# Performance work log

Measured on AMD Instinct MI355X. Metric: run time of the kernel, lower is better.

Reference implementation:

```python
import jax, jax.numpy as jnp
from jax import lax

D_MODEL = 1024
BATCH = 8
SEQ = 2048
DEPTH = 4

GRID_W = 64
CTX_LEN = 256
HEAD_DIM = 64
MIX_HALF = D_MODEL // 2
N_Q_HEADS = MIX_HALF // HEAD_DIM
KV_GROUP = 4
N_KV_HEADS = N_Q_HEADS // KV_GROUP
WINDOW = 128
ATTN_BLOCK = 128
AX_DIM = HEAD_DIM // 2
ROPE_BASE = 10000.0
POOL_WIDTH = MIX_HALF
POOL_WINDOWS = (2, 4, 8, 16)
N_POOL_GROUPS = len(POOL_WINDOWS)
POOL_GROUP = POOL_WIDTH // N_POOL_GROUPS
CONV_WIDTH = 31
MLP_HIDDEN = 4 * D_MODEL
Q_WIDTH = N_Q_HEADS * HEAD_DIM
KV_WIDTH = N_KV_HEADS * HEAD_DIM
IN_WIDTH = POOL_WIDTH + Q_WIDTH + 2 * KV_WIDTH
N_EVEN = (DEPTH + 1) // 2
N_ODD = DEPTH // 2
NORM_EPS = 1e-6
NEG_LOGIT = -1e30


def rms_norm(z, g):
    zf = z.astype(jnp.float32)
    zf = zf * lax.rsqrt(jnp.mean(zf * zf, axis=-1, keepdims=True) + NORM_EPS)
    return (zf * g.astype(jnp.float32)).astype(z.dtype)


def modulate(z, shift, scale):
    return z * (1 + scale) + shift


def rope_angles(S):
    rows = S // GRID_W
    row = jnp.broadcast_to(jnp.arange(rows, dtype=jnp.int32)[:, None], (rows, GRID_W)).reshape(S)
    col = jnp.broadcast_to(jnp.arange(GRID_W, dtype=jnp.int32)[None, :], (rows, GRID_W)).reshape(S)
    inv = ROPE_BASE ** (-jnp.arange(0, AX_DIM, 2, dtype=jnp.float32) / AX_DIM)
    return row.astype(jnp.float32)[:, None] * inv, col.astype(jnp.float32)[:, None] * inv


def rotate_axis(z, ang):
    cos = jnp.cos(ang)[:, None, :]
    sin = jnp.sin(ang)[:, None, :]
    z1, z2 = jnp.split(z, 2, axis=-1)
    return jnp.concatenate([z1 * cos - z2 * sin, z2 * cos + z1 * sin], axis=-1)


def axial_rope(z, ang_r, ang_c):
    zf = z.astype(jnp.float32)
    out = jnp.concatenate([rotate_axis(zf[..., :AX_DIM], ang_r), rotate_axis(zf[..., AX_DIM:], ang_c)], axis=-1)
    return out.astype(z.dtype)


def multiscale_pool(u, pool_w, pool_scale):
    B, S, _ = u.shape
    ug = u.astype(jnp.float32).reshape(B, S, N_POOL_GROUPS, POOL_GROUP)
    cs = jnp.concatenate([jnp.zeros((B, 1, N_POOL_GROUPS, POOL_GROUP), jnp.float32),
                          jnp.cumsum(ug, axis=1)], axis=1)
    t = jnp.arange(S)
    means = []
    for g, w in enumerate(POOL_WINDOWS):
        lo = jnp.clip(t - w // 2, 0, S)
        hi = jnp.clip(t + w - w // 2, 0, S)
        cnt = (hi - lo).astype(jnp.float32)[None, :, None]
        csg = cs[:, :, g]
        means.append((jnp.take(csg, hi, axis=1) - jnp.take(csg, lo, axis=1)) / cnt)
    pooled = jnp.stack(means, axis=2)
    d = (pooled - ug).astype(u.dtype)
    y = jnp.einsum('bsgc,gcd->bsgd', d, pool_w).reshape(B, S, POOL_WIDTH)
    return y * pool_scale


def window_attention(q, k, v, kc, vc, sink):
    B, S = q.shape[0], q.shape[1]
    L = kc.shape[1]
    nb = S // ATTN_BLOCK
    scale = HEAD_DIM ** -0.5
    qb = q.reshape(B, nb, ATTN_BLOCK, N_KV_HEADS, KV_GROUP, HEAD_DIM)
    pad = ((0, 0), (ATTN_BLOCK, ATTN_BLOCK), (0, 0), (0, 0))
    kp = jnp.pad(k, pad).reshape(B, nb + 2, ATTN_BLOCK, N_KV_HEADS, HEAD_DIM)
    vp = jnp.pad(v, pad).reshape(B, nb + 2, ATTN_BLOCK, N_KV_HEADS, HEAD_DIM)
    kw = jnp.concatenate([kp[:, :-2], kp[:, 1:-1], kp[:, 2:]], axis=2)
    vw = jnp.concatenate([vp[:, :-2], vp[:, 1:-1], vp[:, 2:]], axis=2)
    s_band = jnp.einsum('bnqkgd,bnjkd->bnkgqj', qb, kw).astype(jnp.float32) * scale
    qpos = (jnp.arange(nb) * ATTN_BLOCK)[:, None, None] + jnp.arange(ATTN_BLOCK)[None, :, None]
    kpos = (jnp.arange(nb) * ATTN_BLOCK - ATTN_BLOCK)[:, None, None] + jnp.arange(3 * ATTN_BLOCK)[None, None, :]
    valid = (jnp.abs(kpos - qpos) <= WINDOW) & (kpos >= 0) & (kpos < S)
    s_band = jnp.where(valid[None, :, None, None], s_band, NEG_LOGIT)
    s_ctx = jnp.einsum('bnqkgd,blkd->bnkgql', qb, kc).astype(jnp.float32) * scale
    s_sink = jnp.broadcast_to(sink.astype(jnp.float32).reshape(1, 1, N_KV_HEADS, KV_GROUP, 1, 1),
                              s_ctx.shape[:-1] + (1,))
    p = jax.nn.softmax(jnp.concatenate([s_sink, s_ctx, s_band], axis=-1), axis=-1)
    p_ctx = p[..., 1:1 + L].astype(v.dtype)
    p_band = p[..., 1 + L:].astype(v.dtype)
    out = (jnp.einsum('bnkgql,blkd->bnqkgd', p_ctx, vc)
           + jnp.einsum('bnkgqj,bnjkd->bnqkgd', p_band, vw))
    return out.reshape(B, S, Q_WIDTH)


def context_attention(qc, kc, vc, sink):
    B, L = qc.shape[0], qc.shape[1]
    qg = qc.reshape(B, L, N_KV_HEADS, KV_GROUP, HEAD_DIM)
    s = jnp.einsum('blkgd,bmkd->bkglm', qg, kc).astype(jnp.float32) * (HEAD_DIM ** -0.5)
    s_sink = jnp.broadcast_to(sink.astype(jnp.float32).reshape(1, N_KV_HEADS, KV_GROUP, 1, 1), s.shape[:-1] + (1,))
    p = jax.nn.softmax(jnp.concatenate([s_sink, s], axis=-1), axis=-1)[..., 1:].astype(vc.dtype)
    return jnp.einsum('bkglm,bmkd->blkgd', p, vc).reshape(B, L, Q_WIDTH)


def even_mixer(hx, hc, w_in, pool_w, pool_scale, sink, w_out, ang_r, ang_c, ctx_out):
    B, S, _ = hx.shape
    L = hc.shape[1]
    px = hx @ w_in
    u = px[..., :POOL_WIDTH]
    q = px[..., POOL_WIDTH:POOL_WIDTH + Q_WIDTH].reshape(B, S, N_Q_HEADS, HEAD_DIM)
    k = px[..., POOL_WIDTH + Q_WIDTH:POOL_WIDTH + Q_WIDTH + KV_WIDTH].reshape(B, S, N_KV_HEADS, HEAD_DIM)
    v = px[..., POOL_WIDTH + Q_WIDTH + KV_WIDTH:].reshape(B, S, N_KV_HEADS, HEAD_DIM)
    q = axial_rope(q, ang_r, ang_c)
    k = axial_rope(k, ang_r, ang_c)
    pkv = hc @ w_in[:, POOL_WIDTH + Q_WIDTH:]
    kc = pkv[..., :KV_WIDTH].reshape(B, L, N_KV_HEADS, HEAD_DIM)
    vc = pkv[..., KV_WIDTH:].reshape(B, L, N_KV_HEADS, HEAD_DIM)
    y_pool = multiscale_pool(u, pool_w, pool_scale)
    y_attn = window_attention(q, k, v, kc, vc, sink)
    out_x = jnp.concatenate([y_pool, y_attn], axis=-1) @ w_out
    if not ctx_out:
        return out_x, None
    pc = hc @ w_in[:, :POOL_WIDTH + Q_WIDTH]
    uc = pc[..., :POOL_WIDTH]
    qc = pc[..., POOL_WIDTH:].reshape(B, L, N_Q_HEADS, HEAD_DIM)
    yc = jnp.concatenate([multiscale_pool(uc, pool_w, pool_scale), context_attention(qc, kc, vc, sink)], axis=-1)
    return out_x, yc @ w_out


def conformer_conv(h, w_pw1, w_dw, b_dw, ln_g, ln_b, w_pw2):
    a = h @ w_pw1
    a1, a2 = jnp.split(a, 2, axis=-1)
    g = a1 * jax.nn.sigmoid(a2)
    half = CONV_WIDTH // 2
    y = lax.conv_general_dilated(g, w_dw[:, None, :], window_strides=(1,), padding=[(half, half)],
                                 dimension_numbers=('NWC', 'WIO', 'NWC'),
                                 feature_group_count=D_MODEL) + b_dw
    yf = y.astype(jnp.float32)
    mu = jnp.mean(yf, axis=-1, keepdims=True)
    var = jnp.mean(jnp.square(yf - mu), axis=-1, keepdims=True)
    yf = (yf - mu) * lax.rsqrt(var + NORM_EPS) * ln_g.astype(jnp.float32) + ln_b.astype(jnp.float32)
    y = (yf * jax.nn.sigmoid(yf)).astype(h.dtype)
    return y @ w_pw2


def sq_relu_mlp(h, w1, w2):
    return jnp.square(jax.nn.relu(h @ w1)) @ w2


def setup_inputs(seed: int = 0) -> dict:
    key = jax.random.key(seed)
    ks = jax.random.split(key, 24)
    f32 = jnp.float32
    D = D_MODEL

    def nrm(k, shape, s):
        return jax.random.normal(k, shape, f32) * s

    return {
        'x': nrm(ks[0], (BATCH, SEQ, D), 1.0),
        'c': nrm(ks[1], (BATCH, D), 1.0),
        'ctx': nrm(ks[2], (BATCH, CTX_LEN, D), 1.0),
        'c_ctx': nrm(ks[3], (D,), 1.0),
        'w_mod': nrm(ks[4], (DEPTH, D, 6 * D), 0.5 * D ** -0.5),
        'b_mod': nrm(ks[5], (DEPTH, 6 * D), 0.02),
        'norm1_g': 1.0 + nrm(ks[6], (DEPTH, D), 0.02),
        'norm2_g': 1.0 + nrm(ks[7], (DEPTH, D), 0.02),
        'mix_w_in': nrm(ks[8], (N_EVEN, D, IN_WIDTH), D ** -0.5),
        'pool_w': nrm(ks[9], (N_EVEN, N_POOL_GROUPS, POOL_GROUP, POOL_GROUP), POOL_GROUP ** -0.5),
        'pool_scale': 1.0 + nrm(ks[10], (N_EVEN, POOL_WIDTH), 0.02),
        'attn_sink': nrm(ks[11], (N_EVEN, N_Q_HEADS), 0.5),
        'mix_w_out': nrm(ks[12], (N_EVEN, POOL_WIDTH + Q_WIDTH, D), (POOL_WIDTH + Q_WIDTH) ** -0.5),
        'conv_w_pw1': nrm(ks[13], (N_ODD, D, 2 * D), D ** -0.5),
        'conv_w_dw': nrm(ks[14], (N_ODD, CONV_WIDTH, D), CONV_WIDTH ** -0.5),
        'conv_b_dw': nrm(ks[15], (N_ODD, D), 0.02),
        'conv_ln_g': 1.0 + nrm(ks[16], (N_ODD, D), 0.02),
        'conv_ln_b': nrm(ks[17], (N_ODD, D), 0.02),
        'conv_w_pw2': nrm(ks[18], (N_ODD, D, D), D ** -0.5),
        'mlp_w1': nrm(ks[19], (DEPTH, D, MLP_HIDDEN), D ** -0.5),
        'mlp_w2': nrm(ks[20], (DEPTH, MLP_HIDDEN, D), MLP_HIDDEN ** -0.5),
        'final_g': 1.0 + nrm(ks[21], (D,), 0.02),
    }


def reference(x, c, ctx, c_ctx, w_mod, b_mod, norm1_g, norm2_g, mix_w_in, pool_w, pool_scale,
              attn_sink, mix_w_out, conv_w_pw1, conv_w_dw, conv_b_dw, conv_ln_g, conv_ln_b,
              conv_w_pw2, mlp_w1, mlp_w2, final_g):
    S = x.shape[1]
    ang_r, ang_c = rope_angles(S)
    silu_c = jax.nn.silu(c)
    silu_cc = jax.nn.silu(c_ctx)
    last_reader = ((DEPTH - 1) // 2) * 2
    xc = ctx
    for l in range(DEPTH):
        mod = silu_c @ w_mod[l] + b_mod[l]
        sh1, sc1, g1, sh2, sc2, g2 = [m[:, None, :] for m in jnp.split(mod, 6, axis=-1)]
        need_ctx = l <= last_reader
        upd_ctx = l < last_reader
        if need_ctx:
            sh1c, sc1c, g1c, sh2c, sc2c, g2c = jnp.split(silu_cc @ w_mod[l] + b_mod[l], 6, axis=-1)
        hx = modulate(rms_norm(x, norm1_g[l]), sh1, sc1)
        if l % 2 == 0:
            i = l // 2
            hc = modulate(rms_norm(xc, norm1_g[l]), sh1c, sc1c)
            out_x, out_c = even_mixer(hx, hc, mix_w_in[i], pool_w[i], pool_scale[i], attn_sink[i],
                                      mix_w_out[i], ang_r, ang_c, upd_ctx)
        else:
            i = l // 2
            conv_args = (conv_w_pw1[i], conv_w_dw[i], conv_b_dw[i], conv_ln_g[i], conv_ln_b[i], conv_w_pw2[i])
            out_x = conformer_conv(hx, *conv_args)
            if upd_ctx:
                hc = modulate(rms_norm(xc, norm1_g[l]), sh1c, sc1c)
                out_c = conformer_conv(hc, *conv_args)
        x = x + g1 * out_x
        x = x + g2 * sq_relu_mlp(modulate(rms_norm(x, norm2_g[l]), sh2, sc2), mlp_w1[l], mlp_w2[l])
        if upd_ctx:
            xc = xc + g1c * out_c
            xc = xc + g2c * sq_relu_mlp(modulate(rms_norm(xc, norm2_g[l]), sh2c, sc2c), mlp_w1[l], mlp_w2[l])
    return rms_norm(x, final_g)
```

## Files before the change

kernel.hip:

```cpp
#ifndef P_MOD
#define P_MOD 1
#endif
#ifndef P_TR
#define P_TR 1
#endif
#ifndef P_FOLD
#define P_FOLD 1
#endif
#ifndef P_SHW
#define P_SHW 1
#endif
#ifndef P_FIN
#define P_FIN 1
#endif
#ifndef P_L0N
#define P_L0N 1
#endif
#include <hip/hip_runtime.h>
#include <hip/hip_cooperative_groups.h>
#include <cstdio>
#include <cstdint>
namespace cg = cooperative_groups;
namespace pg8 {
#define PG8_LAS __attribute__((address_space(3)))
// ... 365 lines not shown
        LAS float* st = (LAS float*)lds;
        LAS float* red = (LAS float*)(lds + 36864);
        for (int idx = tid; idx < 9 * 1024; idx += 512) { const int j = idx >> 10, k = idx & 1023; const float v = j < 8 ? a.in[1][j * 1024 + k] : a.in[3][k]; st[idx] = v / (1.f + __expf(-v)); }
        __syncthreads();
        float* MOD = (float*)(ws + WS_MOD);
        for (int pr_ = 0; pr_ < P_MOD; ++pr_)
        for (int it = blockIdx.x; it < 384; it += G) {
            const int l = it / 96, n0 = (it % 96) * 64;
            const float* wp = a.in[4] + ((size_t)l * 1024 + wave * 128) * 6144 + n0 + lane;
            float acc[9];
#pragma unroll
            for (int j = 0; j < 9; ++j) acc[j] = 0.f;
#pragma unroll 8
            for (int k4 = 0; k4 < 32; ++k4) {
                float w[4];
#pragma unroll
                for (int e = 0; e < 4; ++e) w[e] = wp[(size_t)(4 * k4 + e) * 6144];
#pragma unroll
                for (int j = 0; j < 9; ++j) { const f32x4 sv = *(const LAS f32x4*)(st + j * 1024 + wave * 128 + 4 * k4); acc[j] += sv[0] * w[0] + sv[1] * w[1] + sv[2] * w[2] + sv[3] * w[3]; }
            }
#pragma unroll
            for (int j = 0; j < 9; ++j) red[(wave * 9 + j) * 64 + lane] = acc[j];
            __syncthreads();
            for (int idx = tid; idx < 576; idx += 512) { const int j = idx >> 6, ln = idx & 63; float s = a.in[5][l * 6144 + n0 + ln];
#pragma unroll
                for (int w8 = 0; w8 < 8; ++w8) s += red[(w8 * 9 + j) * 64 + ln];
                MOD[((size_t)l * 9 + j) * 6144 + n0 + ln] = s; }
            __syncthreads();
        }
    }
    LAS float* scr = (LAS float*)(lds + 57344 + wave * 8704);
    const int gw = blockIdx.x * 8 + wave, NGW = G * 8;
    bf16* WinT = (bf16*)(ws + WS_WIN); bf16* WoutT = (bf16*)(ws + WS_WOUT); bf16* Pw1T = (bf16*)(ws + WS_PW1); bf16* Pw2T = (bf16*)(ws + WS_PW2); bf16* W1T = (bf16*)(ws + WS_W1); bf16* W2T = (bf16*)(ws + WS_W2);
    constexpr int I_WIN = 16 * 40, I_WOA = 8 * 32, I_PW1 = 16 * 64, I_PW2 = 16 * 32, I_W1 = 16 * 128, I_W2 = 64 * 32;
    constexpr int NITEMS = 2 * I_WIN + 2 * I_WOA + 2 * I_PW1 + 2 * I_PW2 + 4 * I_W1 + 4 * I_W2;
    for (int pr_ = 0; pr_ < P_FOLD; ++pr_)
    for (int it = gw; it < 2048; it += NGW) { const int l = it >> 10; fold_item(a.in[9] + (size_t)l * 4 * 128 * 128, a.in[10] + l * 512, a.in[12] + (size_t)l * D * D, WoutT + (size_t)l * D * D, __builtin_amdgcn_readfirstlane(it & 1023), lane); }
    for (int pr_ = 0; pr_ < P_TR; ++pr_)
    for (int it = gw; it < NITEMS; it += NGW) {
        int r = it;
        if (r < 4 * I_W1) { const int l = r / I_W1; transpose_item(a.in[19] + (size_t)l * D * HIDN, HIDN, 0, W1T + (size_t)l * D * HIDN, D, 0, HIDN / 32, r % I_W1, false, scr, lane); continue; } r -= 4 * I_W1;
        if (r < 4 * I_W2) { const int l = r / I_W2; transpose_item(a.in[20] + (size_t)l * D * HIDN, D, 0, W2T + (size_t)l * D * HIDN, HIDN, 0, D / 32, r % I_W2, false, scr, lane); continue; } r -= 4 * I_W2;
        if (r < 2 * I_WIN) { const int l = r / I_WIN; transpose_item(a.in[8] + (size_t)l * D * INW, INW, 0, WinT + (size_t)l * D * INW, D, 0, INW / 32, r % I_WIN, false, scr, lane); continue; } r -= 2 * I_WIN;
        if (r < 2 * I_WOA) { const int l = r / I_WOA; transpose_item(a.in[12] + (size_t)l * D * D, D, 512, WoutT + (size_t)l * D * D, D, 512, D / 32, r % I_WOA, false, scr, lane); continue; } r -= 2 * I_WOA;
        if (r < 2 * I_PW1) { const int l = r / I_PW1; transpose_item(a.in[13] + (size_t)l * D * 2048, 2048, 0, Pw1T + (size_t)l * D * 2048, D, 0, 2048 / 32, r % I_PW1, true, scr, lane); continue; } r -= 2 * I_PW1;
        { const int l = r / I_PW2; transpose_item(a.in[18] + (size_t)l * D * D, D, 0, Pw2T + (size_t)l * D * D, D, 0, D / 32, r % I_PW2, false, scr, lane); }
    }
}

template <int MODE, int NSPLIT> DI void phase_norm(const Args& a, int G, int rbeg, int rend, const float* gvec, const float* modl, int sci) {
    const int tid = threadIdx.x, lane = tid & 63, wave = tid >> 6, gw = blockIdx.x * 8 + wave, NGW = G * 8;
    float* X = (float*)(a.ws + WS_X); bf16* H = (bf16*)(a.ws + WS_H); float* RSS = (float*)(a.ws + WS_RSS);
#define PN_SRC(r_) (MODE == 1 ? ((r_) < TX ? a.in[0] + (size_t)(r_) * D : a.in[2] + (size_t)((r_) - TX) * D) : (MODE == 2 ? a.in[2] + (size_t)((r_) - TX) * D : X + (size_t)(r_) * D))
    f32x4 vn[4];
    { const int r = rbeg + gw; if (r < rend) { const f32x4* s4 = (const f32x4*)PN_SRC(r) + lane;
#pragma unroll
        for (int q = 0; q < 4; ++q) vn[q] = s4[64 * q]; } }
#pragma unroll 1
    for (int r = rbeg + gw; r < rend; r += NGW) {
        const int j = r < TX ? (r >> 11) : 8;
        f32x4 v[4]; float ss = 0.f;
#pragma unroll
        for (int q = 0; q < 4; ++q) v[q] = vn[q];
        { const int rn = r + NGW; if (rn < rend) { const f32x4* s4 = (const f32x4*)PN_SRC(rn) + lane;
#pragma unroll
            for (int q = 0; q < 4; ++q) vn[q] = s4[64 * q]; } }
        if (MODE != 1) {
            const v2u* p2 = (const v2u*)(a.ws + WS_PART) + (size_t)(r - TX) * 256 + lane;
#pragma unroll
            for (int ks = 0; ks < NSPLIT; ++ks)
#pragma unroll
                for (int q = 0; q < 4; ++q) { const v2u u2 = p2[(size_t)ks * 2048 * 256 + 64 * q]; v[q] += (f32x4){bflo(u2.x), bfhi(u2.x), bflo(u2.y), bfhi(u2.y)}; }
        }
#pragma unroll
        for (int q = 0; q < 4; ++q) { if (MODE != 1) ((f32x4*)(X + (size_t)r * D))[lane + 64 * q] = v[q]; ss += (v[q][0] * v[q][0] + v[q][1] * v[q][1]) + (v[q][2] * v[q][2] + v[q][3] * v[q][3]); }
        ss = wave_sum(ss);
        if (lane < 16) RSS[(size_t)r * 16 + lane] = lane == 0 ? ss : 0.f;
        const f32x4* g4 = (const f32x4*)gvec + lane; const f32x4* sc4 = (const f32x4*)(modl + j * 6144 + sci * 1024) + lane;
#pragma unroll
        for (int q = 0; q < 4; ++q) {
            const f32x4 y = (v[q] * g4[64 * q]) * (sc4[64 * q] + 1.f);
            v2u o; o.x = pk2(y[0], y[1]); o.y = pk2(y[2], y[3]);
            *(v2u*)(H + (size_t)r * D + 4 * (lane + 64 * q)) = o;
        }
    }
#undef PN_SRC
}
DI void phase_shw(const Args& a, int G) {
    const int tid = threadIdx.x, lane = tid & 63, wave = tid >> 6, gw = blockIdx.x * 8 + wave, NGW = G * 8;
    const float* MOD = (const float*)(a.ws + WS_MOD); float* SHW = (float*)(a.ws + WS_SHW);
    constexpr int NGRP = (2 * 1280 + 2 * 2048 + 4 * 4096) / 32;
    const int r = lane & 31, h = lane >> 5, j = r;
#pragma unroll 1
    for (int grp = gw; grp < NGRP; grp += NGW) {
        const int it = grp * 32; int l, slot, n0; const bf16* bt;
        if (it < 4 * 4096) { l = it >> 12; slot = 1; n0 = it & 4095; bt = (const bf16*)(a.ws + WS_W1) + ((size_t)l * HIDN + n0) * D; }
        else if (it < 4 * 4096 + 2 * 1280) { const int q = it - 4 * 4096; l = 2 * (q / 1280); slot = 0; n0 = q % 1280; bt = (const bf16*)(a.ws + WS_WIN) + ((size_t)(l >> 1) * INW + n0) * D; }
        else { const int q = it - 4 * 4096 - 2 * 1280; l = 2 * (q >> 11) + 1; slot = 0; n0 = q & 2047; bt = (const bf16*)(a.ws + WS_PW1) + ((size_t)(l >> 1) * 2048 + n0) * D; }
        const bf16* ap = bt + (size_t)r * D + 8 * h;
        const float* sp = MOD + ((size_t)l * 9 + (j < 9 ? j : 0)) * 6144 + (slot ? 3 : 0) * 1024 + 8 * h;
        f32x16 acc;
#pragma unroll
        for (int i = 0; i < 16; ++i) acc[i] = 0.f;
#pragma unroll 8
        for (int s = 0; s < 64; ++s) {
            const bf16x8 av = *(const bf16x8*)(ap + 16 * s);
            v4u bw = {0u, 0u, 0u, 0u};
            if (j < 9) { const f32x4 s0 = *(const f32x4*)(sp + 16 * s), s1 = *(const f32x4*)(sp + 16 * s + 4); bw.x = pk2(s0[0], s0[1]); bw.y = pk2(s0[2], s0[3]); bw.z = pk2(s1[0], s1[1]); bw.w = pk2(s1[2], s1[3]); }
            acc = __builtin_amdgcn_mfma_f32_32x32x16_bf16(av, __builtin_bit_cast(bf16x8, bw), acc, 0, 0, 0);
        }
        if (j < 9) { float* op = SHW + (((size_t)l * 2 + slot) * 9 + j) * 4096 + n0 + 4 * h;
#pragma unroll
            for (int i = 0; i < 16; ++i) op[(i & 3) + 8 * (i >> 2)] = acc[i]; }
    }
}
DI void phase_final(const Args& a, int G) {
    const int tid = threadIdx.x, lane = tid & 63, wave = tid >> 6, gw = blockIdx.x * 8 + wave, NGW = G * 8;
    const float* X = (const float*)(a.ws + WS_X);
    const f32x4* g4 = (const f32x4*)a.in[21] + lane;
    const bool al = (G & 7) == 0;
    const int lw = ((int)blockIdx.x >> 3) * 8 + wave, nlw = (G >> 3) * 8;
    for (int it_ = 0; al ? (lw + it_ * nlw < SEQ) : (gw + it_ * NGW < TX); it_ += 2) {
        const int r = al ? ((int)blockIdx.x & 7) * SEQ + lw + it_ * nlw : gw + it_ * NGW;
        const int r1 = al ? r + nlw : r + NGW; const bool has1 = al ? (lw + (it_ + 1) * nlw < SEQ) : (r1 < TX);
        const f32x4* s0 = (const f32x4*)(X + (size_t)r * D) + lane; const f32x4* s1 = (const f32x4*)(X + (size_t)(has1 ? r1 : r) * D) + lane;
        f32x4 v0[4], v1[4]; float ss0 = 0.f, ss1 = 0.f;
#pragma unroll
        for (int q = 0; q < 4; ++q) { v0[q] = s0[64 * q]; v1[q] = s1[64 * q]; }
#pragma unroll
        for (int q = 0; q < 4; ++q) { ss0 += (v0[q][0] * v0[q][0] + v0[q][1] * v0[q][1]) + (v0[q][2] * v0[q][2] + v0[q][3] * v0[q][3]); ss1 += (v1[q][0] * v1[q][0] + v1[q][1] * v1[q][1]) + (v1[q][2] * v1[q][2] + v1[q][3] * v1[q][3]); }
#pragma unroll
        for (int o = 1; o < 64; o <<= 1) { ss0 += __shfl_xor(ss0, o); ss1 += __shfl_xor(ss1, o); }
        const float rs0 = 1.f / sqrtf(ss0 * (1.f / D) + NORM_EPS), rs1 = 1.f / sqrtf(ss1 * (1.f / D) + NORM_EPS);
#pragma unroll
        for (int q = 0; q < 4; ++q) { ((f32x4*)(a.out + (size_t)r * D))[lane + 64 * q] = v0[q] * rs0 * g4[64 * q]; if (has1) ((f32x4*)(a.out + (size_t)r1 * D))[lane + 64 * q] = v1[q] * rs1 * g4[64 * q]; }
    }
}

DI void phase_pool(const Args& a, int G, int nrows) {
    const int tid = threadIdx.x, lane = tid & 63, wave = tid >> 6, gw = blockIdx.x * 8 + wave, NGW = G * 8;
    const bf16* PX = (const bf16*)(a.ws + WS_PX); bf16* A2 = (bf16*)(a.ws + WS_A2);
    const int g = lane >> 4, half = 1 << g, ch = 8 * lane;
#pragma unroll 1
    for (int cs = gw; cs < nrows / 8; cs += NGW) {
        const int wgs = cs >> 3, ngr = nrows / 64, c = ((G & 7) == 0 && (ngr & 7) == 0) ? ((wgs & 7) * (ngr >> 3) + (wgs >> 3)) * 8 + (cs & 7) : cs;
        const int r0 = 8 * c; int seq_lo, Ls; if (r0 < TX) { seq_lo = r0 & ~(SEQ - 1); Ls = SEQ; } else { seq_lo = TX + ((r0 - TX) & ~(CTXL - 1)); Ls = CTXL; }
        const int seq_hi = seq_lo + Ls;
        v4u raw[24];
#pragma unroll
        for (int j = 0; j < 24; ++j) { const int rr = r0 - 8 + j; v4u z = {0u, 0u, 0u, 0u}; if (rr >= seq_lo && rr < seq_hi) z = *(const v4u*)(PX + (size_t)rr * INW + ch); raw[j] = z; }
        float inv[8];
#pragma unroll
        for (int t = 0; t < 8; ++t) { const int r = r0 + t; inv[t] = 1.f / (float)(min(r + half, seq_hi) - max(r - half, seq_lo)); }
        unsigned outw[8][4];
#pragma unroll
        for (int q = 0; q < 4; ++q) {
            f32x2 f[24];
#pragma unroll
            for (int j = 0; j < 24; ++j) { const unsigned u = raw[j][q]; f[j] = (f32x2){bflo(u), bfhi(u)}; }
#pragma unroll
            for (int t = 0; t < 8; ++t) {
                const f32x2 w1 = f[t + 7] + f[t + 8];
                const f32x2 w2 = w1 + (f[t + 6] + f[t + 9]);
                const f32x2 w4 = w2 + ((f[t + 4] + f[t + 5]) + (f[t + 10] + f[t + 11]));
                const f32x2 w8 = w4 + (((f[t] + f[t + 1]) + (f[t + 2] + f[t + 3])) + ((f[t + 12] + f[t + 13]) + (f[t + 14] + f[t + 15])));
                f32x2 w = g == 0 ? w1 : (g == 1 ? w2 : (g == 2 ? w4 : w8));
                w = w * inv[t] - f[t + 8];
                outw[t][q] = pk2(w.x, w.y);
            }
        }
#pragma unroll
        for (int t = 0; t < 8; ++t) { v4u o; o.x = outw[t][0]; o.y = outw[t][1]; o.z = outw[t][2]; o.w = outw[t][3]; *(v4u*)(A2 + (size_t)(r0 + t) * D + ch) = o; }
    }
}

constexpr int AT_KSB = 128 * 144, AT_VROW = 264, AT_BUF = AT_KSB + 64 * AT_VROW;
constexpr int NQB = 1;
DI void attn_unit(LAS unsigned char* lds, const bf16* PX, bf16* A2, const float* sink, int qrow0, int kvh, int hp, int ctxrow0, int xrow0, int nblk  ) {
    const int tid = threadIdx.x, lane = tid & 63, wave = __builtin_amdgcn_readfirstlane(tid >> 6);
    const int g = hp * (2 * NQB) + wave / (4 / NQB), qoff = (wave % (4 / NQB)) * 32 * NQB, hq = 4 * kvh + g, r = lane & 31, h = lane >> 5;
    const int nch = nblk < 0 ? 2 : 3 + (nblk > 0) + (nblk < 15);
    bf16x8 qf[NQB][4];
#pragma unroll
    for (int qb = 0; qb < NQB; ++qb)
#pragma unroll
        for (int ks = 0; ks < 4; ++ks) qf[qb][ks] = *(const bf16x8*)(PX + (size_t)(qrow0 + qoff + 32 * qb + r) * INW + 512 + 64 * hq + 16 * ks + 8 * h);
    float mrun[NQB], lrun[NQB]; f32x16 O[NQB][2];
    const float sk = sink[hq] * LOG2E;
#pragma unroll
    for (int qb = 0; qb < NQB; ++qb) { mrun[qb] = sk; lrun[qb] = h == 0 ? 1.f : 0.f;
#pragma unroll
        for (int db = 0; db < 2; ++db)
#pragma unroll
            for (int i = 0; i < 16; ++i) O[qb][db][i] = 0.f; }
    v4u kreg[2], vreg[2];
#define AT_ROW(ci) ((ci) < 2 ? ctxrow0 + 128 * (ci) : xrow0 + 128 * (nblk - 1 + ((ci) - 2) + (nblk == 0 ? 1 : 0)))
#define AT_ISSUE(ci) do { const int row_ = AT_ROW(ci); _Pragma("unroll") for (int i_ = 0; i_ < 2; ++i_) { const int p_ = tid + 512 * i_; \
        kreg[i_] = *(const v4u*)(PX + (size_t)(row_ + (p_ >> 3)) * INW + 1024 + 64 * kvh + 8 * (p_ & 7)); \
// ... 55 lines not shown
#pragma unroll
            for (int s = 0; s < 4; ++s)
#pragma unroll
                for (int db = 0; db < 2; ++db) O[0][db] = __builtin_amdgcn_mfma_f32_32x32x16_bf16(vf[db][s], pf[s], O[0][db], 0, 0, 0);
        }
        if (ci + 1 < nch) AT_COMMIT((ci + 1) & 1);
        __syncthreads();
    }
#pragma unroll
    for (int qb = 0; qb < NQB; ++qb) {
        const float lt = lrun[qb] + __shfl_xor(lrun[qb], 32), inv = 1.f / lt;
        bf16* orow = A2 + (size_t)(qrow0 + qoff + 32 * qb + r) * D + 512 + 64 * hq;
#pragma unroll
        for (int db = 0; db < 2; ++db)
#pragma unroll
            for (int gq = 0; gq < 4; ++gq) { v2u o; o.x = pk2(O[qb][db][4 * gq] * inv, O[qb][db][4 * gq + 1] * inv); o.y = pk2(O[qb][db][4 * gq + 2] * inv, O[qb][db][4 * gq + 3] * inv);
                *(v2u*)(orow + 32 * db + 8 * gq + 4 * h) = o; }
    }
#undef AT_ROW
#undef AT_ISSUE
#undef AT_COMMIT
}
DI void phase_attn(const Args& a, LAS unsigned char* lds, int G, int layer_i, bool with_ctx) {
    const bf16* PX = (const bf16*)(a.ws + WS_PX); bf16* A2 = (bf16*)(a.ws + WS_A2);
    const float* sink = a.in[11] + layer_i * 8;
    constexpr int UPB = 2 / NQB;
    const int nunits = (256 + (with_ctx ? 32 : 0)) * UPB;
    if (NQB == 1 && (G & 7) == 0) {
        const int b = blockIdx.x & 7, per = 64 + (with_ctx ? 8 : 0);
        for (int hl = blockIdx.x >> 3; hl < per; hl += G >> 3) {
            if (hl < 64) { const int kvh = hl >> 5, n = (hl >> 1) & 15, hp = hl & 1; attn_unit(lds, PX, A2, sink, b * SEQ + 128 * n, kvh, hp, TX + b * CTXL, b * SEQ, n); }
            else { const int hc = hl - 64, kvh = hc >> 2, cn = (hc >> 1) & 1, hp = hc & 1; attn_unit(lds, PX, A2, sink, TX + b * CTXL + 128 * cn, kvh, hp, TX + b * CTXL, 0, -1); }
        }
        return;
    }
    for (int uu = blockIdx.x; uu < nunits; uu += G) {
        const int u = uu / UPB, hp = uu % UPB;
        if (u < 256) { const int b = u >> 5, kvh = (u >> 4) & 1, n = u & 15; attn_unit(lds, PX, A2, sink, b * SEQ + 128 * n, kvh, hp, TX + b * CTXL, b * SEQ, n); }
        else { const int v = u - 256, b = v >> 2, kvh = (v >> 1) & 1, cn = v & 1; attn_unit(lds, PX, A2, sink, TX + b * CTXL + 128 * cn, kvh, hp, TX + b * CTXL, 0, -1); }
    }
}

constexpr int CT = 16;
DI void phase_conv(const Args& a, LAS unsigned char* lds, int G, int li, int nrows) {
    const int tid = threadIdx.x, ch = 2 * tid;
    const bf16* Gb = (const bf16*)(a.ws + WS_PX); bf16* Y = (bf16*)(a.ws + WS_A2);
    f32x2 wv[31];
#pragma unroll
    for (int k = 0; k < 31; ++k) wv[k] = *(const f32x2*)(a.in[14] + ((size_t)li * 31 + k) * D + ch);
    const f32x2 bias = *(const f32x2*)(a.in[15] + li * D + ch), lg = *(const f32x2*)(a.in[16] + li * D + ch), lb = *(const f32x2*)(a.in[17] + li * D + ch);
    LAS f32x2* red = (LAS f32x2*)lds;
    LAS f32x2* stats = (LAS f32x2*)(lds + 131072);
    const int ntiles = nrows / CT;
#pragma unroll 1
    for (int slot = blockIdx.x; slot < ntiles; slot += G) {
        const int tile = ((G & 7) == 0 && (ntiles & 7) == 0) ? (slot & 7) * (ntiles >> 3) + (slot >> 3) : slot;
        const int r0 = tile * CT;
        int lo, hi; if (r0 < TX) { lo = r0 & ~(SEQ - 1); hi = lo + SEQ; } else { lo = TX + ((r0 - TX) & ~(CTXL - 1)); hi = lo + CTXL; }
        f32x2 v[CT + 30];
#pragma unroll
        for (int j = 0; j < CT + 30; ++j) { const int rr = r0 - 15 + j; unsigned u = 0u; if (rr >= lo && rr < hi) u = *(const unsigned*)(Gb + (size_t)rr * D + ch); v[j].x = bflo(u); v[j].y = bfhi(u); }
        f32x2 acc[CT];
#pragma unroll
        for (int t = 0; t < CT; ++t) { acc[t] = bias;
#pragma unroll
            for (int k = 0; k < 31; ++k) acc[t] += wv[k] * v[t + k]; }
#pragma unroll
        for (int t = 0; t < CT; ++t) { f32x2 sq; sq.x = acc[t].x + acc[t].y; sq.y = acc[t].x * acc[t].x + acc[t].y * acc[t].y; red[t * 512 + tid] = sq; }
        __syncthreads();
        { const int t = tid >> 5, p = tid & 31; f32x2 s = {0.f, 0.f};
#pragma unroll
            for (int e = 0; e < 16; ++e) s += red[t * 512 + p + 32 * e];
#pragma unroll
            for (int o = 1; o < 32; o <<= 1) { s.x += __shfl_xor(s.x, o); s.y += __shfl_xor(s.y, o); }
            if (p == 0) { const float mean = s.x * (1.f / D), var = fmaxf(s.y * (1.f / D) - mean * mean, 0.f); f32x2 st; st.x = mean; st.y = 1.f / sqrtf(var + NORM_EPS); stats[t] = st; } }
        __syncthreads();
#pragma unroll
        for (int t = 0; t < CT; ++t) { const f32x2 st = stats[t]; f32x2 y = (acc[t] - st.x) * st.y * lg + lb;
            y.x = y.x * __builtin_amdgcn_rcpf(1.f + __expf(-y.x)); y.y = y.y * __builtin_amdgcn_rcpf(1.f + __expf(-y.y));
            *(unsigned*)(Y + (size_t)(r0 + t) * D + ch) = pk2(y.x, y.y); }
    }
}

struct OrderX : pg8::StaticOrder {
    int nextra;
    __device__ __forceinline__ bool next(int i, pg8::Unit& u) const {
        const long Lx = (long)i * G + c; const bool inmain = Lx < nwg;
        pg8::Unit m; m.pm = 0; m.pn = 0; m.kb = 0; m.nt = ntf;
        if (inmain) pg8::StaticOrder::next(i, m);
        const int e = (int)(Lx - nwg);
        u.pm = inmain ? m.pm : 64 + e; u.pn = inmain ? m.pn : 4; u.kb = 0; u.nt = ntf;
        return inmain || e < nextra; }
};
struct OrderSplit : pg8::StaticOrder {
    int nsplit;
    __device__ __forceinline__ bool next(int i, pg8::Unit& u) const {
        const long Lx = (long)i * G + c; const bool inmain = Lx < nwg;
        pg8::Unit m; m.pm = 0; m.pn = 0; m.kb = 0; m.nt = ntf;
        if (inmain) pg8::StaticOrder::next(i, m);
        const int e = (int)(Lx - nwg), ns = nsplit > 0 ? nsplit : 1, t = e / ns, ks = e - t * ns, nts = ntf / ns;
        u.pm = inmain ? m.pm : 64 + (t >> 2); u.pn = inmain ? m.pn : (t & 3); u.nt = inmain ? ntf : nts; u.kb = inmain ? 0 : ks * nts * 128;
        return inmain || e < 32 * nsplit; }
};

#define XB_TMO      128
#define XB_XCNT(j)  (256  + 64 * (j))
#define XB_XSUB(j)  (1280 + 64 * (j))
#define XB_XGEN(j)  (2304 + 64 * (j))
#define XB_TOP      3328
#define XB_TOPGEN   3392
#define XCD_BAR_WORDS 3456
#define XB_SPIN_CAP (1u << 18)

__device__ __forceinline__ unsigned xb_ld(unsigned* p)              { return __hip_atomic_load(p, __ATOMIC_RELAXED, __HIP_MEMORY_SCOPE_AGENT); }
__device__ __forceinline__ unsigned xb_add(unsigned* p, unsigned v) { return __hip_atomic_fetch_add(p, v, __ATOMIC_RELAXED, __HIP_MEMORY_SCOPE_AGENT); }
__device__ __forceinline__ unsigned xb_xcc_id() { return (unsigned)__builtin_amdgcn_s_getreg((3 << 11) | 20) & 0xFu; }
#define XB_SPIN(cond, bar) do { unsigned _sp = 0; while (cond) { __builtin_amdgcn_s_sleep(1); \
    if ((++_sp & 255u) == 0u) { if (xb_ld(&(bar)[XB_TMO])) break; if (_sp > XB_SPIN_CAP) { atomicAdd(&(bar)[XB_TMO], 1u); break; } } } } while (0)

struct XcdBarrier {
    unsigned* bar; unsigned x;
    volatile LAS unsigned* st;
};

__device__ __forceinline__ XcdBarrier xcd_barrier_post(unsigned* bar, volatile LAS unsigned* st) {
    XcdBarrier b; b.bar = bar; b.x = xb_xcc_id(); b.st = st;
    if (threadIdx.x == 0) (void)xb_add(&bar[XB_XCNT(b.x)], 1u);
    return b;
}
__device__ __forceinline__ void xcd_barrier_complete(unsigned* bar, unsigned x, unsigned& nloc, unsigned& nx) {
    const unsigned G = gridDim.x * gridDim.y * gridDim.z;
    unsigned sum, cnt, mine, sp = 0u;
    for (;;) {
        sum = 0u; cnt = 0u; mine = 0u;
#pragma unroll
        for (unsigned j = 0; j < 16; ++j) { const unsigned c = xb_ld(&bar[XB_XCNT(j)]); sum += c; cnt += (c > 0u) ? 1u : 0u; mine = (j == x) ? c : mine; }
        if (sum == G) break;
        __builtin_amdgcn_s_sleep(1);
        if ((++sp & 255u) == 0u) { if (xb_ld(&bar[XB_TMO])) break; if (sp > XB_SPIN_CAP) { atomicAdd(&bar[XB_TMO], 1u); break; } }
    }
    nloc = mine > 0u ? mine : 1u; nx = cnt > 0u ? cnt : 1u;
}

__device__ __forceinline__ void xcd_barrier(const XcdBarrier& b, bool wb = true) {
    asm volatile("s_waitcnt vmcnt(0)" ::: "memory");
    __syncthreads();
    if (threadIdx.x == 0) {
        unsigned* bar = b.bar;
        __builtin_amdgcn_s_waitcnt(0);
        unsigned nloc = b.st[0], nx = b.st[1];
        if (nloc == 0u) { xcd_barrier_complete(bar, b.x, nloc, nx); b.st[0] = nloc; b.st[1] = nx; }
        const unsigned old = xb_add(&bar[XB_XSUB(b.x)], 1u);
        const unsigned gen = old / nloc;
        if (old + 1u == (gen + 1u) * nloc) {
            if (wb) __builtin_amdgcn_fence(__ATOMIC_RELEASE, "agent");
            asm volatile("s_waitcnt vmcnt(0)" ::: "memory");
            if (wb) {
            const unsigned og = xb_add(&bar[XB_TOP], 1u);
            const unsigned tg = og / nx;
            if (og + 1u == (tg + 1u) * nx) xb_add(&bar[XB_TOPGEN], 1u);
            else XB_SPIN(xb_ld(&bar[XB_TOPGEN]) == tg, bar);
            }
            __builtin_amdgcn_fence(__ATOMIC_ACQUIRE, "agent");
            xb_add(&bar[XB_XGEN(b.x)], 1u);
            asm volatile("s_waitcnt vmcnt(0)" ::: "memory");
        } else {
            XB_SPIN(xb_ld(&bar[XB_XGEN(b.x)]) == gen, bar);
            __builtin_amdgcn_fence(__ATOMIC_ACQUIRE, "agent");
            asm volatile("s_waitcnt vmcnt(0)" ::: "memory");
        }
    }
    __syncthreads();
}
#define IN(k) (lo <= (k) && (k) < hi)
#ifndef REP_SYNC
#define REP_SYNC 1
#endif
#ifndef REP_W1
#define REP_W1 1
#endif
#ifndef REP_RES
#define REP_RES 1
#endif
#ifndef REP_ATTN
#define REP_ATTN 1
#endif
#ifndef REP_POOL
#define REP_POOL 1
#endif
#ifndef REP_CONV
#define REP_CONV 1
#endif
#ifndef REP_NORM
#define REP_NORM 1
#endif
#ifndef REP_PREP
#define REP_PREP 1
#endif
#define SEAM(k) do { if (IN(k) && IN((k) + 1)) { for (int r_ = 0; r_ < REP_SYNC; ++r_) { xcd_barrier(xb); } } } while (0)
#define SEAM_L(k) do { if (IN(k) && IN((k) + 1)) xcd_barrier(xb, !regular); } while (0)
#define SEAM_X(k) do { if (l >= 2) SEAM_L(k); else SEAM(k); } while (0)
template <int l> DI void layer_fwd(const Args& a, LAS unsigned char* lds, cg::grid_group& grid, const XcdBarrier& xb, int G, int lo, int hi, bool regular) {
    unsigned char* ws = a.ws;
    float* X = (float*)(ws + WS_X); bf16* H = (bf16*)(ws + WS_H); bf16* PX = (bf16*)(ws + WS_PX); bf16* A2 = (bf16*)(ws + WS_A2); bf16* HB = (bf16*)(ws + WS_HID);
    const float* MOD = (const float*)(ws + WS_MOD); float* RSS = (float*)(ws + WS_RSS); const float* SHW = (const float*)(ws + WS_SHW); float* PART = (float*)(ws + WS_PART);
    constexpr int p0 = 1 + 7 * l, li = l >> 1;
    const float* modl = MOD + (size_t)l * 9 * 6144;
    constexpr int Mrows = l < 2 ? TT : TX;
    const pg8::RowScale R0{RSS, SHW + (size_t)(l * 2 + 0) * 9 * 4096}, R1{RSS, SHW + (size_t)(l * 2 + 1) * 9 * 4096};
    if (l <= 2) {
        if (IN(p0)) { if (l == 0) { for (int pr_ = 0; pr_ < P_L0N; ++pr_) phase_norm<1, 0>(a, G, 0, TT, a.in[6], modl, 1); for (int pr_ = 0; pr_ < P_SHW; ++pr_) phase_shw(a, G); } else phase_norm<0, 8>(a, G, TX, TT, a.in[6] + l * D, modl, 1); }
        SEAM(p0);
    }
    if ((l & 1) == 0) {
        if (IN(p0 + 1)) { pg8::Gemm g{H, (const bf16*)(ws + WS_WIN) + (size_t)li * INW * D, l == 0 ? TT : TX, INW, D};
            OrderX S; S.init(g.M, INW, G, (int)blockIdx.x, D); S.nextra = l == 0 ? 0 : 8;
            pg8::EpiPX E{PX, (const float*)(ws + WS_TAB), 0.125f * LOG2E, R0};
            pg8::gemm_phase<pg8::EpiPX, OrderX, true, true>(lds, g, S, E); }
        SEAM_X(p0 + 1);
        if (IN(p0 + 2)) {
            for (int r_ = 0; r_ < REP_ATTN; ++r_) phase_attn(a, lds, G, li, l == 0);
            for (int r_ = 0; r_ < REP_POOL; ++r_) phase_pool(a, G, Mrows); }
        SEAM_X(p0 + 2);
        if (IN(p0 + 3)) { pg8::Gemm g{A2, (const bf16*)(ws + WS_WOUT) + (size_t)li * D * D, Mrows, D, D};
            OrderSplit S; S.init(TX, D, G, (int)blockIdx.x, D); S.nsplit = l < 2 ? 4 : 0;
            pg8::EpiRes<true> E{X, modl, 2 * 1024, D / 64, PART, a.in[7] + l * D, modl + 4 * 1024, H, RSS, l == 0 ? a.in[0] : (const float*)X};
#if REP_RES > 1
            { pg8::EpiRes<true> E0{X, (const float*)(ws + WS_ZERO), 0, D / 64, PART, a.in[7] + l * D, modl + 4 * 1024, H, RSS}; pg8::gemm_phase<pg8::EpiRes<true>, OrderSplit, true, true>(lds, g, S, E0); }
#endif
            pg8::gemm_phase<pg8::EpiRes<true>, OrderSplit, true, true>(lds, g, S, E); }
        SEAM(p0 + 3);
    } else {
        if (IN(p0 + 1)) { pg8::Gemm g{H, (const bf16*)(ws + WS_PW1) + (size_t)li * 2048 * D, Mrows, 2048, D};
            pg8::StaticOrder S; S.init(Mrows, 2048, G, (int)blockIdx.x, D);
            pg8::EpiGLU E{PX, R0};
            pg8::gemm_phase<pg8::EpiGLU, pg8::StaticOrder, true, true>(lds, g, S, E); }
        SEAM_X(p0 + 1);
        if (IN(p0 + 2)) { for (int r_ = 0; r_ < REP_CONV; ++r_) { phase_conv(a, lds, G, li, Mrows); __syncthreads(); } }
        SEAM_X(p0 + 2);
        if (IN(p0 + 3)) { pg8::Gemm g{A2, (const bf16*)(ws + WS_PW2) + (size_t)li * D * D, Mrows, D, D};
            OrderSplit S; S.init(TX, D, G, (int)blockIdx.x, D); S.nsplit = l < 2 ? 4 : 0;
            pg8::EpiRes<true> E{X, modl, 2 * 1024, D / 64, PART, a.in[7] + l * D, modl + 4 * 1024, H, RSS, l == 0 ? a.in[0] : (const float*)X};
#if REP_RES > 1
            { pg8::EpiRes<true> E0{X, (const float*)(ws + WS_ZERO), 0, D / 64, PART, a.in[7] + l * D, modl + 4 * 1024, H, RSS}; pg8::gemm_phase<pg8::EpiRes<true>, OrderSplit, true, true>(lds, g, S, E0); }
#endif
            pg8::gemm_phase<pg8::EpiRes<true>, OrderSplit, true, true>(lds, g, S, E); }
        SEAM(p0 + 3);
    }
    if (l < 2) {
        if (IN(p0 + 4)) phase_norm<(l == 0 ? 2 : 0), 4>(a, G, TX, TT, a.in[7] + l * D, modl, 4);
        SEAM(p0 + 4);
    }
    if (IN(p0 + 5)) { pg8::Gemm g{H, (const bf16*)(ws + WS_W1) + (size_t)l * D * HIDN, Mrows, HIDN, D};
        pg8::StaticOrder S; S.init(Mrows, HIDN, G, (int)blockIdx.x, D);
        pg8::EpiSq E{HB, R1};
        pg8::gemm_phase<pg8::EpiSq, pg8::StaticOrder, true, true>(lds, g, S, E);
#if REP_W1 > 1
        pg8::gemm_phase<pg8::EpiSq, pg8::StaticOrder, true, true>(lds, g, S, E);
#endif
        }
    SEAM_X(p0 + 5);
    if (IN(p0 + 6)) { pg8::Gemm g{HB, (const bf16*)(ws + WS_W2) + (size_t)l * D * HIDN, Mrows, D, HIDN};
        OrderSplit S; S.init(TX, D, G, (int)blockIdx.x, HIDN); S.nsplit = l < 2 ? 8 : 0;
        constexpr int ln = l < 3 ? l + 1 : 3;
        pg8::EpiRes<(l < 3)> E{X, modl, 5 * 1024, HIDN / 64, PART, a.in[6] + ln * D, MOD + (size_t)ln * 9 * 6144 + 1 * 1024, H, RSS, X};
#if REP_RES > 1
        { pg8::EpiRes<(l < 3)> E0{X, (const float*)(ws + WS_ZERO), 0, HIDN / 64, PART, a.in[6] + ln * D, MOD + (size_t)ln * 9 * 6144 + 1 * 1024, H, RSS}; pg8::gemm_phase<pg8::EpiRes<(l < 3)>, OrderSplit, true, true>(lds, g, S, E0); }
#endif
        pg8::gemm_phase<pg8::EpiRes<(l < 3)>, OrderSplit, true, true>(lds, g, S, E); }
    if (l == 3) SEAM_L(p0 + 6); else SEAM(p0 + 6);
}
__global__ void __launch_bounds__(512, 2) mega_fwd(Args a) {
    extern __shared__ __attribute__((aligned(16))) unsigned char lds_raw[];
    LAS unsigned char* lds = (LAS unsigned char*)lds_raw;
    const int G = gridDim.x, lo = a.ph_lo, hi = a.ph_hi;
    cg::grid_group grid = cg::this_grid();
    volatile LAS unsigned* xst = (volatile LAS unsigned*)(lds + LDS_BYTES - 64);
    if (threadIdx.x == 0) { xst[0] = 0u; xst[1] = 0u; }
    __syncthreads();
    XcdBarrier xb = xcd_barrier_post((unsigned*)(a.ws + WS_BAR), xst);
    unsigned* xid = (unsigned*)(a.ws + WS_ZERO);
    if (threadIdx.x == 0) xid[blockIdx.x] = xb.x;
    if (a.ph_hi < 0) grid.sync();
    unsigned char* ws = a.ws;
    float* X = (float*)(ws + WS_X); bf16* H = (bf16*)(ws + WS_H); bf16* PX = (bf16*)(ws + WS_PX); bf16* A2 = (bf16*)(ws + WS_A2); bf16* HB = (bf16*)(ws + WS_HID);
    const float* MOD = (const float*)(ws + WS_MOD);
    if (IN(0)) { for (int r_ = 0; r_ < REP_PREP; ++r_) { phase_prep(a, lds, G); __syncthreads(); } }
    SEAM(0);
    bool regular = false;
    if (IN(0) && IN(1)) {
        int ok = ((G & 7) == 0) ? 1 : 0;
        for (int t = threadIdx.x; t < G; t += 512) ok &= (xid[t] == xid[t & 7]) ? 1 : 0;
        if (threadIdx.x < 8) for (int k = 0; k < (int)threadIdx.x; ++k) ok &= (xid[threadIdx.x] != xid[k]) ? 1 : 0;
        regular = __syncthreads_and(ok) != 0;
    }
    layer_fwd<0>(a, lds, grid, xb, G, lo, hi, false); layer_fwd<1>(a, lds, grid, xb, G, lo, hi, false); layer_fwd<2>(a, lds, grid, xb, G, lo, hi, regular); layer_fwd<3>(a, lds, grid, xb, G, lo, hi, regular);
    if (IN(29)) { for (int pr_ = 0; pr_ < P_FIN; ++pr_) phase_final(a, G); }
#undef IN
#undef SEAM
}

extern "C" void kernel_launch(void* const* d_in, const int* in_sizes, int n_in, void* d_out, int out_size, void* d_ws, size_t ws_size, hipStream_t stream) {
    static int grid = 0;
    if (grid == 0) {
        if (n_in != 22 || in_sizes[0] != TX * D || out_size != TX * D || ws_size < WS_END) { fprintf(stderr, "kernel_launch: unexpected shapes (n_in %d, in0 %d, out %d, ws %zu)\n", n_in, n_in > 0 ? in_sizes[0] : -1, out_size, ws_size); grid = -1; return; }
        int dev = 0, cus = 0, per_cu = 0;
        if (hipGetDevice(&dev) != hipSuccess || hipDeviceGetAttribute(&cus, hipDeviceAttributeMultiprocessorCount, dev) != hipSuccess) { grid = -1; return; }
        if (hipFuncSetAttribute((const void*)mega_fwd, hipFuncAttributeMaxDynamicSharedMemorySize, LDS_BYTES) != hipSuccess) { fprintf(stderr, "kernel_launch: hipFuncSetAttribute failed\n"); grid = -1; return; }
        if (hipOccupancyMaxActiveBlocksPerMultiprocessor(&per_cu, (const void*)mega_fwd, 512, LDS_BYTES) != hipSuccess || per_cu < 1) { fprintf(stderr, "kernel_launch: occupancy query says %d blocks per CU\n", per_cu); (void)hipGetLastError(); per_cu = 1; }
        grid = cus * 1;
    }
    if (grid < 0) return;
    Args a{};
    for (int i = 0; i < 22; ++i) a.in[i] = (const float*)d_in[i];
    a.out = (float*)d_out; a.ws = (unsigned char*)d_ws;
#if MK_COOP
    if (hipMemsetAsync((char*)d_ws + WS_BAR, 0, BAR_BYTES + (REP_RES > 1 ? 9 * 6144 * 4 : 0), stream) != hipSuccess) { fprintf(stderr, "kernel_launch: memset failed\n"); return; }
    a.ph_lo = 0; a.ph_hi = NPHASE;
    void* args[] = {&a};
    hipError_t e = hipLaunchCooperativeKernel((const void*)mega_fwd, dim3(grid), dim3(512), args, LDS_BYTES, stream);
    if (e != hipSuccess) fprintf(stderr, "kernel_launch: cooperative launch failed: %s (grid %d)\n", hipGetErrorString(e), grid);
#else
    for (int p = 0; p < NPHASE; ++p) { a.ph_lo = p; a.ph_hi = p + 1; hipLaunchKernelGGL(mega_fwd, dim3(grid), dim3(512), LDS_BYTES, stream, a); }
#endif
}
```

Before: 2.129 ms.

## Partition layers 0-1 work per XCD and use XCD-local barriers between phases

```diff
diff --git a/kernel.hip b/kernel.hip
--- a/kernel.hip
+++ b/kernel.hip
@@ -441,17 +441,19 @@
     const int tid = threadIdx.x, lane = tid & 63, wave = tid >> 6, gw = blockIdx.x * 8 + wave, NGW = G * 8;
     float* X = (float*)(a.ws + WS_X); bf16* H = (bf16*)(a.ws + WS_H); float* RSS = (float*)(a.ws + WS_RSS);
 #define PN_SRC(r_) (MODE == 1 ? ((r_) < TX ? a.in[0] + (size_t)(r_) * D : a.in[2] + (size_t)((r_) - TX) * D) : (MODE == 2 ? a.in[2] + (size_t)((r_) - TX) * D : X + (size_t)(r_) * D))
+    const bool al_ = MODE != 1 && (G & 7) == 0;
+    const int rfirst = al_ ? TX + CTXL * ((int)blockIdx.x & 7) + ((int)blockIdx.x >> 3) * 8 + wave : rbeg + gw, rstep = al_ ? (G >> 3) * 8 : NGW, rlim = al_ ? TX + CTXL * ((int)blockIdx.x & 7) + CTXL : rend;
     f32x4 vn[4];
-    { const int r = rbeg + gw; if (r < rend) { const f32x4* s4 = (const f32x4*)PN_SRC(r) + lane;
+    { const int r = rfirst; if (r < rlim) { const f32x4* s4 = (const f32x4*)PN_SRC(r) + lane;
 #pragma unroll
         for (int q = 0; q < 4; ++q) vn[q] = s4[64 * q]; } }
 #pragma unroll 1
-    for (int r = rbeg + gw; r < rend; r += NGW) {
+    for (int r = rfirst; r < rlim; r += rstep) {
         const int j = r < TX ? (r >> 11) : 8;
         f32x4 v[4]; float ss = 0.f;
 #pragma unroll
         for (int q = 0; q < 4; ++q) v[q] = vn[q];
-        { const int rn = r + NGW; if (rn < rend) { const f32x4* s4 = (const f32x4*)PN_SRC(rn) + lane;
+        { const int rn = r + rstep; if (rn < rlim) { const f32x4* s4 = (const f32x4*)PN_SRC(rn) + lane;
 #pragma unroll
             for (int q = 0; q < 4; ++q) vn[q] = s4[64 * q]; } }
         if (MODE != 1) {
@@ -530,9 +532,11 @@
     const int tid = threadIdx.x, lane = tid & 63, wave = tid >> 6, gw = blockIdx.x * 8 + wave, NGW = G * 8;
     const bf16* PX = (const bf16*)(a.ws + WS_PX); bf16* A2 = (bf16*)(a.ws + WS_A2);
     const int g = lane >> 4, half = 1 << g, ch = 8 * lane;
+    const bool alp = (G & 7) == 0;
+    const int lwp = ((int)blockIdx.x >> 3) * 8 + wave, nlwp = (G >> 3) * 8, nper = nrows == TT ? 288 : 256;
 #pragma unroll 1
-    for (int cs = gw; cs < nrows / 8; cs += NGW) {
-        const int wgs = cs >> 3, ngr = nrows / 64, c = ((G & 7) == 0 && (ngr & 7) == 0) ? ((wgs & 7) * (ngr >> 3) + (wgs >> 3)) * 8 + (cs & 7) : cs;
+    for (int cs = alp ? lwp : gw; cs < (alp ? nper : nrows / 8); cs += (alp ? nlwp : NGW)) {
+        const int c = alp ? (cs < 256 ? 256 * ((int)blockIdx.x & 7) + cs : TX / 8 + 32 * ((int)blockIdx.x & 7) + (cs - 256)) : cs;
         const int r0 = 8 * c; int seq_lo, Ls; if (r0 < TX) { seq_lo = r0 & ~(SEQ - 1); Ls = SEQ; } else { seq_lo = TX + ((r0 - TX) & ~(CTXL - 1)); Ls = CTXL; }
         const int seq_hi = seq_lo + Ls;
         v4u raw[24];
@@ -694,9 +698,11 @@
     LAS f32x2* red = (LAS f32x2*)lds;
     LAS f32x2* stats = (LAS f32x2*)(lds + 131072);
     const int ntiles = nrows / CT;
+    const bool alc = (G & 7) == 0;
+    const int npc = nrows == TT ? 144 : 128;
 #pragma unroll 1
-    for (int slot = blockIdx.x; slot < ntiles; slot += G) {
-        const int tile = ((G & 7) == 0 && (ntiles & 7) == 0) ? (slot & 7) * (ntiles >> 3) + (slot >> 3) : slot;
+    for (int slot = alc ? ((int)blockIdx.x >> 3) : (int)blockIdx.x; slot < (alc ? npc : ntiles); slot += (alc ? (G >> 3) : G)) {
+        const int tile = alc ? (slot < 128 ? 128 * ((int)blockIdx.x & 7) + slot : TX / CT + 16 * ((int)blockIdx.x & 7) + (slot - 128)) : slot;
         const int r0 = tile * CT;
         int lo, hi; if (r0 < TX) { lo = r0 & ~(SEQ - 1); hi = lo + SEQ; } else { lo = TX + ((r0 - TX) & ~(CTXL - 1)); hi = lo + CTXL; }
         f32x2 v[CT + 30];
@@ -734,13 +740,19 @@
         u.pm = inmain ? m.pm : 64 + e; u.pn = inmain ? m.pn : 4; u.kb = 0; u.nt = ntf;
         return inmain || e < nextra; }
 };
+struct OrderBatch : pg8::StaticOrder {
+    __device__ __forceinline__ bool next(int i, pg8::Unit& u) const {
+        const int xcd = c & 7, rank = c >> 3, Gx = (G - xcd + 7) >> 3, lid = i * Gx + rank, pn = lid / 9, prow = lid - 9 * pn;
+        u.pm = prow < 8 ? 8 * xcd + prow : 64 + xcd; u.pn = pn; u.kb = 0; u.nt = ntf;
+        return lid < 9 * nN; }
+};
 struct OrderSplit : pg8::StaticOrder {
     int nsplit;
     __device__ __forceinline__ bool next(int i, pg8::Unit& u) const {
         const long Lx = (long)i * G + c; const bool inmain = Lx < nwg;
         pg8::Unit m; m.pm = 0; m.pn = 0; m.kb = 0; m.nt = ntf;
         if (inmain) pg8::StaticOrder::next(i, m);
-        const int e = (int)(Lx - nwg), ns = nsplit > 0 ? nsplit : 1, t = e / ns, ks = e - t * ns, nts = ntf / ns;
+        const int e = (int)(Lx - nwg), ns = nsplit > 0 ? nsplit : 1, q_ = e >> 3, t = ((e & 7) << 2) | (q_ & 3), ks = q_ >> 2, nts = ntf / ns;
         u.pm = inmain ? m.pm : 64 + (t >> 2); u.pn = inmain ? m.pn : (t & 3); u.nt = inmain ? ntf : nts; u.kb = inmain ? 0 : ks * nts * 128;
         return inmain || e < 32 * nsplit; }
 };
@@ -841,7 +853,7 @@
 #endif
 #define SEAM(k) do { if (IN(k) && IN((k) + 1)) { for (int r_ = 0; r_ < REP_SYNC; ++r_) { xcd_barrier(xb); } } } while (0)
 #define SEAM_L(k) do { if (IN(k) && IN((k) + 1)) xcd_barrier(xb, !regular); } while (0)
-#define SEAM_X(k) do { if (l >= 2) SEAM_L(k); else SEAM(k); } while (0)
+#define SEAM_X(k) SEAM_L(k)
 template <int l> DI void layer_fwd(const Args& a, LAS unsigned char* lds, cg::grid_group& grid, const XcdBarrier& xb, int G, int lo, int hi, bool regular) {
     unsigned char* ws = a.ws;
     float* X = (float*)(ws + WS_X); bf16* H = (bf16*)(ws + WS_H); bf16* PX = (bf16*)(ws + WS_PX); bf16* A2 = (bf16*)(ws + WS_A2); bf16* HB = (bf16*)(ws + WS_HID);
@@ -856,9 +868,12 @@
     }
     if ((l & 1) == 0) {
         if (IN(p0 + 1)) { pg8::Gemm g{H, (const bf16*)(ws + WS_WIN) + (size_t)li * INW * D, l == 0 ? TT : TX, INW, D};
-            OrderX S; S.init(g.M, INW, G, (int)blockIdx.x, D); S.nextra = l == 0 ? 0 : 8;
-            pg8::EpiPX E{PX, (const float*)(ws + WS_TAB), 0.125f * LOG2E, R0};
-            pg8::gemm_phase<pg8::EpiPX, OrderX, true, true>(lds, g, S, E); }
+            if constexpr (l == 0) { OrderBatch S; S.init(g.M, INW, G, (int)blockIdx.x, D);
+                pg8::EpiPX E{PX, (const float*)(ws + WS_TAB), 0.125f * LOG2E, R0};
+                pg8::gemm_phase<pg8::EpiPX, OrderBatch, true, true>(lds, g, S, E); }
+            else { OrderX S; S.init(g.M, INW, G, (int)blockIdx.x, D); S.nextra = 8;
+                pg8::EpiPX E{PX, (const float*)(ws + WS_TAB), 0.125f * LOG2E, R0};
+                pg8::gemm_phase<pg8::EpiPX, OrderX, true, true>(lds, g, S, E); } }
         SEAM_X(p0 + 1);
         if (IN(p0 + 2)) {
             for (int r_ = 0; r_ < REP_ATTN; ++r_) phase_attn(a, lds, G, li, l == 0);
@@ -871,12 +886,15 @@
             { pg8::EpiRes<true> E0{X, (const float*)(ws + WS_ZERO), 0, D / 64, PART, a.in[7] + l * D, modl + 4 * 1024, H, RSS}; pg8::gemm_phase<pg8::EpiRes<true>, OrderSplit, true, true>(lds, g, S, E0); }
 #endif
             pg8::gemm_phase<pg8::EpiRes<true>, OrderSplit, true, true>(lds, g, S, E); }
-        SEAM(p0 + 3);
+        if (l < 2) SEAM_L(p0 + 3); else SEAM(p0 + 3);
     } else {
         if (IN(p0 + 1)) { pg8::Gemm g{H, (const bf16*)(ws + WS_PW1) + (size_t)li * 2048 * D, Mrows, 2048, D};
-            pg8::StaticOrder S; S.init(Mrows, 2048, G, (int)blockIdx.x, D);
+            if constexpr (l == 1) { OrderBatch S; S.init(Mrows, 2048, G, (int)blockIdx.x, D);
             pg8::EpiGLU E{PX, R0};
-            pg8::gemm_phase<pg8::EpiGLU, pg8::StaticOrder, true, true>(lds, g, S, E); }
+                pg8::gemm_phase<pg8::EpiGLU, OrderBatch, true, true>(lds, g, S, E); }
+            else { pg8::StaticOrder S; S.init(Mrows, 2048, G, (int)blockIdx.x, D);
+            pg8::EpiGLU E{PX, R0};
+                pg8::gemm_phase<pg8::EpiGLU, pg8::StaticOrder, true, true>(lds, g, S, E); } }
         SEAM_X(p0 + 1);
         if (IN(p0 + 2)) { for (int r_ = 0; r_ < REP_CONV; ++r_) { phase_conv(a, lds, G, li, Mrows); __syncthreads(); } }
         SEAM_X(p0 + 2);
@@ -887,19 +905,19 @@
             { pg8::EpiRes<true> E0{X, (const float*)(ws + WS_ZERO), 0, D / 64, PART, a.in[7] + l * D, modl + 4 * 1024, H, RSS}; pg8::gemm_phase<pg8::EpiRes<true>, OrderSplit, true, true>(lds, g, S, E0); }
 #endif
             pg8::gemm_phase<pg8::EpiRes<true>, OrderSplit, true, true>(lds, g, S, E); }
-        SEAM(p0 + 3);
+        if (l < 2) SEAM_L(p0 + 3); else SEAM(p0 + 3);
     }
     if (l < 2) {
         if (IN(p0 + 4)) phase_norm<(l == 0 ? 2 : 0), 4>(a, G, TX, TT, a.in[7] + l * D, modl, 4);
         SEAM(p0 + 4);
     }
     if (IN(p0 + 5)) { pg8::Gemm g{H, (const bf16*)(ws + WS_W1) + (size_t)l * D * HIDN, Mrows, HIDN, D};
-        pg8::StaticOrder S; S.init(Mrows, HIDN, G, (int)blockIdx.x, D);
+        if constexpr (l < 2) { OrderBatch S; S.init(Mrows, HIDN, G, (int)blockIdx.x, D);
         pg8::EpiSq E{HB, R1};
-        pg8::gemm_phase<pg8::EpiSq, pg8::StaticOrder, true, true>(lds, g, S, E);
-#if REP_W1 > 1
-        pg8::gemm_phase<pg8::EpiSq, pg8::StaticOrder, true, true>(lds, g, S, E);
-#endif
+            pg8::gemm_phase<pg8::EpiSq, OrderBatch, true, true>(lds, g, S, E); }
+        else { pg8::StaticOrder S; S.init(Mrows, HIDN, G, (int)blockIdx.x, D);
+        pg8::EpiSq E{HB, R1};
+            pg8::gemm_phase<pg8::EpiSq, pg8::StaticOrder, true, true>(lds, g, S, E); }
         }
     SEAM_X(p0 + 5);
     if (IN(p0 + 6)) { pg8::Gemm g{HB, (const bf16*)(ws + WS_W2) + (size_t)l * D * HIDN, Mrows, D, HIDN};
@@ -910,7 +928,7 @@
         { pg8::EpiRes<(l < 3)> E0{X, (const float*)(ws + WS_ZERO), 0, HIDN / 64, PART, a.in[6] + ln * D, MOD + (size_t)ln * 9 * 6144 + 1 * 1024, H, RSS}; pg8::gemm_phase<pg8::EpiRes<(l < 3)>, OrderSplit, true, true>(lds, g, S, E0); }
 #endif
         pg8::gemm_phase<pg8::EpiRes<(l < 3)>, OrderSplit, true, true>(lds, g, S, E); }
-    if (l == 3) SEAM_L(p0 + 6); else SEAM(p0 + 6);
+    if (l == 2) SEAM(p0 + 6); else SEAM_L(p0 + 6);
 }
 __global__ void __launch_bounds__(512, 2) mega_fwd(Args a) {
     extern __shared__ __attribute__((aligned(16))) unsigned char lds_raw[];
@@ -936,7 +954,7 @@
         if (threadIdx.x < 8) for (int k = 0; k < (int)threadIdx.x; ++k) ok &= (xid[threadIdx.x] != xid[k]) ? 1 : 0;
         regular = __syncthreads_and(ok) != 0;
     }
-    layer_fwd<0>(a, lds, grid, xb, G, lo, hi, false); layer_fwd<1>(a, lds, grid, xb, G, lo, hi, false); layer_fwd<2>(a, lds, grid, xb, G, lo, hi, regular); layer_fwd<3>(a, lds, grid, xb, G, lo, hi, regular);
+    layer_fwd<0>(a, lds, grid, xb, G, lo, hi, regular); layer_fwd<1>(a, lds, grid, xb, G, lo, hi, regular); layer_fwd<2>(a, lds, grid, xb, G, lo, hi, regular); layer_fwd<3>(a, lds, grid, xb, G, lo, hi, regular);
     if (IN(29)) { for (int pr_ = 0; pr_ < P_FIN; ++pr_) phase_final(a, G); }
 #undef IN
 #undef SEAM
```

Result: no change. 2.091 ms (-1.8%).
